# Kernel tuning notes

Measured on AMD Instinct MI355X. Metric: run time of the kernel, lower is better.

Reference implementation:

```python
import math
import jax
import jax.numpy as jnp
from jax import lax
import numpy as np

D_MODEL = 2048
BATCH = 4
SEQ = 4096
DEPTH = 2

HEAD_DIM = 128
D_FF = 5632
PLE_DIM = 256
ROPE_THETA = 10000.0
NORM_EPS = 1e-6
Q_BLOCK = 128
GATHER_Q_BLOCK = 64

A_HEADS = 8
A_QK_DIM = 64
A_V_DIM = 2 * A_QK_DIM
B_GROUPS = ((128, 1), (512, 4), (2048, 16))
B_HEADS_PER_GROUP = 4
B_HEADS = B_HEADS_PER_GROUP * len(B_GROUPS)
C_HEADS = 8
C_Q_LORA = 512
C_KV_LORA = 256
C_NOPE = 128
C_ROPE = 64
C_V = 128
D_HEADS = 8
MOBA_BLOCK = 256
MOBA_TOPK = 3

A_Q_WIDTH = A_HEADS * 2 * A_QK_DIM
A_V_WIDTH = A_HEADS * A_V_DIM
B_WIDTH = B_HEADS * HEAD_DIM
AB_SPLITS = (A_Q_WIDTH, A_Q_WIDTH, A_V_WIDTH, B_WIDTH, B_WIDTH, B_WIDTH)
AB_IN = sum(AB_SPLITS)
AB_OUT = A_V_WIDTH + B_HEADS_PER_GROUP * HEAD_DIM
D_WIDTH = D_HEADS * HEAD_DIM
CD_SPLITS = (C_Q_LORA, C_KV_LORA, C_ROPE, D_WIDTH, D_WIDTH, D_WIDTH)
CD_IN = sum(CD_SPLITS)
CD_OUT = C_HEADS * C_V + D_WIDTH


def rms_norm(x, gain):
    xf = x.astype(jnp.float32)
    xf = xf * lax.rsqrt(jnp.mean(xf * xf, axis=-1, keepdims=True) + NORM_EPS)
    return (xf * gain.astype(jnp.float32)).astype(x.dtype)


def rope_tables(seq, dim):
    inv = 1.0 / (ROPE_THETA ** (jnp.arange(0, dim, 2, dtype=jnp.float32) / dim))
    ang = jnp.arange(seq, dtype=jnp.float32)[:, None] * inv[None, :]
    return jnp.cos(ang), jnp.sin(ang)


def apply_rope(x, cos, sin):
    x1, x2 = jnp.split(x, 2, axis=-1)
    c = cos.astype(x.dtype)
    s = sin.astype(x.dtype)
    return jnp.concatenate([x1 * c - x2 * s, x2 * c + x1 * s], axis=-1)


def split_cols(z, sizes):
    return jnp.split(z, np.cumsum(sizes)[:-1].tolist(), axis=-1)


def swiglu(h, w_gu, w_down):
    g, u = jnp.split(h @ w_gu, 2, axis=-1)
    return (jax.nn.silu(g) * u) @ w_down


def sweep_query_blocks(block_fn, seq, block):
    out = lax.map(block_fn, jnp.arange(seq // block))
    n, b, h, t, d = out.shape
    return jnp.moveaxis(out, 0, 2).reshape(b, h, n * t, d)


def causal_attention(q, k, v, scale):
    s = q.shape[2]
    kpos = jnp.arange(s)

    def block(i):
        q0 = i * Q_BLOCK
        qb = lax.dynamic_slice_in_dim(q, q0, Q_BLOCK, axis=2)
        qpos = q0 + jnp.arange(Q_BLOCK)
        sc = jnp.einsum('bhqd,bhkd->bhqk', qb, k).astype(jnp.float32) * scale
        sc = jnp.where(kpos[None, :] <= qpos[:, None], sc, -jnp.inf)
        pr = jax.nn.softmax(sc, axis=-1).astype(v.dtype)
        return jnp.einsum('bhqk,bhkd->bhqd', pr, v)

    return sweep_query_blocks(block, s, Q_BLOCK)


def diff_attention(q, k, v, lam, scale):
    s = v.shape[2]
    kpos = jnp.arange(s)

    def block(i):
        q0 = i * Q_BLOCK
        qb = lax.dynamic_slice_in_dim(q, q0, Q_BLOCK, axis=3)
        qpos = q0 + jnp.arange(Q_BLOCK)
        sc = jnp.einsum('bhmqd,bhmkd->bhmqk', qb, k).astype(jnp.float32) * scale
        sc = jnp.where(kpos[None, :] <= qpos[:, None], sc, -jnp.inf)
        pr = jax.nn.softmax(sc, axis=-1)
        attn = (pr[:, :, 0] - lam * pr[:, :, 1]).astype(v.dtype)
        return jnp.einsum('bhqk,bhkd->bhqd', attn, v)

    return sweep_query_blocks(block, s, Q_BLOCK)


def dilated_window_attention(q, k, v):
    b, _, s, d = q.shape
    n_g = len(B_GROUPS)
    qg_all = q.reshape(b, n_g, B_HEADS_PER_GROUP, s, d)
    kg_all = k.reshape(b, n_g, B_HEADS_PER_GROUP, s, d)
    vg_all = v.reshape(b, n_g, B_HEADS_PER_GROUP, s, d)
    scale = d ** -0.5

    def block(i):
        q0 = i * GATHER_Q_BLOCK
        qpos = q0 + jnp.arange(GATHER_Q_BLOCK)
        outs, lses = [], []
        for g, (window, dil) in enumerate(B_GROUPS):
            n_keys = window // dil + 1
            idx = qpos[:, None] - dil * jnp.arange(n_keys)[None, :]
            valid = idx >= 0
            idx = jnp.maximum(idx, 0)
            qb = lax.dynamic_slice_in_dim(qg_all[:, g], q0, GATHER_Q_BLOCK, axis=2)
            kb = jnp.take(kg_all[:, g], idx, axis=2)
            vb = jnp.take(vg_all[:, g], idx, axis=2)
            sc = jnp.einsum('bhqd,bhqnd->bhqn', qb, kb).astype(jnp.float32) * scale
            sc = jnp.where(valid, sc, -jnp.inf)
            lse = jax.nn.logsumexp(sc, axis=-1)
            pr = jnp.exp(sc - lse[..., None]).astype(v.dtype)
            outs.append(jnp.einsum('bhqn,bhqnd->bhqd', pr, vb))
            lses.append(lse)
        wts = jax.nn.softmax(jnp.stack(lses), axis=0).astype(v.dtype)
        return jnp.einsum('gbhq,gbhqd->bhqd', wts, jnp.stack(outs))

    return sweep_query_blocks(block, s, GATHER_Q_BLOCK)


def moba_attention(q, k, v):
    b, h, s, d = q.shape
    scale = d ** -0.5
    n_blk = -(-s // MOBA_BLOCK)
    pad = n_blk * MOBA_BLOCK - s
    widths = ((0, 0), (0, 0), (0, pad), (0, 0))
    k_pad = jnp.pad(k, widths)
    v_pad = jnp.pad(v, widths)
    k_blocks = k_pad.reshape(b, h, n_blk, MOBA_BLOCK, d)
    v_blocks = v_pad.reshape(b, h, n_blk, MOBA_BLOCK, d)
    k_mean = jnp.mean(k_blocks.astype(jnp.float32), axis=3).astype(k.dtype)
    top_k = min(MOBA_TOPK, n_blk - 1)
    n_sel = top_k * MOBA_BLOCK
    b_idx = jnp.arange(b)[:, None, None, None]
    h_idx = jnp.arange(h)[None, :, None, None]

    def block(i):
        q0 = i * GATHER_Q_BLOCK
        qpos = q0 + jnp.arange(GATHER_Q_BLOCK)
        own = q0 // MOBA_BLOCK
        qb = lax.dynamic_slice_in_dim(q, q0, GATHER_Q_BLOCK, axis=2)
        k_own = lax.dynamic_slice_in_dim(k_pad, own * MOBA_BLOCK, MOBA_BLOCK, axis=2)
        v_own = lax.dynamic_slice_in_dim(v_pad, own * MOBA_BLOCK, MOBA_BLOCK, axis=2)
        kpos = own * MOBA_BLOCK + jnp.arange(MOBA_BLOCK)
        s_own = jnp.einsum('bhqd,bhkd->bhqk', qb, k_own).astype(jnp.float32) * scale
        s_own = jnp.where(kpos[None, :] <= qpos[:, None], s_own, -jnp.inf)
        if top_k == 0:
            pr = jax.nn.softmax(s_own, axis=-1).astype(v.dtype)
            return jnp.einsum('bhqk,bhkd->bhqd', pr, v_own)
        gate = jnp.einsum('bhqd,bhnd->bhqn', qb, k_mean).astype(jnp.float32)
        gate = jnp.where(jnp.arange(n_blk) < own, gate, -jnp.inf)
        _, sel = lax.top_k(gate, top_k)
        sel_ok = sel < own
        k_sel = k_blocks[b_idx, h_idx, sel]
        v_sel = v_blocks[b_idx, h_idx, sel].reshape(b, h, GATHER_Q_BLOCK, n_sel, d)
        s_sel = jnp.einsum('bhqd,bhqnld->bhqnl', qb, k_sel).astype(jnp.float32) * scale
        s_sel = jnp.where(sel_ok[..., None], s_sel, -jnp.inf).reshape(b, h, GATHER_Q_BLOCK, n_sel)
        pr = jax.nn.softmax(jnp.concatenate([s_sel, s_own], axis=-1), axis=-1).astype(v.dtype)
        return (jnp.einsum('bhqn,bhqnd->bhqd', pr[..., :n_sel], v_sel)
                + jnp.einsum('bhqk,bhkd->bhqd', pr[..., n_sel:], v_own))

    return sweep_query_blocks(block, s, GATHER_Q_BLOCK)


def ab_mixer(h, w_in, lam_params, subln, w_out, layer_idx, rope64, rope128):
    b, s, _ = h.shape
    qa, ka, va, qb, kb, vb = split_cols(h @ w_in, AB_SPLITS)
    qa = apply_rope(qa.reshape(b, s, A_HEADS, 2, A_QK_DIM).transpose(0, 2, 3, 1, 4), *rope64)
    ka = apply_rope(ka.reshape(b, s, A_HEADS, 2, A_QK_DIM).transpose(0, 2, 3, 1, 4), *rope64)
    va = va.reshape(b, s, A_HEADS, A_V_DIM).transpose(0, 2, 1, 3)
    lam_init = 0.8 - 0.6 * math.exp(-0.3 * layer_idx)
    lp = lam_params.astype(jnp.float32)
    lam = jnp.exp(jnp.sum(lp[0] * lp[1])) - jnp.exp(jnp.sum(lp[2] * lp[3])) + lam_init
    oa = diff_attention(qa, ka, va, lam, A_QK_DIM ** -0.5)
    oa = rms_norm(oa, subln) * (1.0 - lam_init)
    qb = apply_rope(qb.reshape(b, s, B_HEADS, HEAD_DIM).transpose(0, 2, 1, 3), *rope128)
    kb = apply_rope(kb.reshape(b, s, B_HEADS, HEAD_DIM).transpose(0, 2, 1, 3), *rope128)
    vb = vb.reshape(b, s, B_HEADS, HEAD_DIM).transpose(0, 2, 1, 3)
    ob = dilated_window_attention(qb, kb, vb)
    o = jnp.concatenate([oa, ob], axis=1).transpose(0, 2, 1, 3).reshape(b, s, AB_OUT)
    return o @ w_out


def cd_mixer(h, w_in, q_norm, w_uq, kv_norm, w_ukv, w_out, rope64, rope128):
    b, s, _ = h.shape
    c_q, c_kv, k_rope, qd, kd, vd = split_cols(h @ w_in, CD_SPLITS)
    qc = (rms_norm(c_q, q_norm) @ w_uq).reshape(b, s, C_HEADS, C_NOPE + C_ROPE).transpose(0, 2, 1, 3)
    kv = (rms_norm(c_kv, kv_norm) @ w_ukv).reshape(b, s, C_HEADS, C_NOPE + C_V).transpose(0, 2, 1, 3)
    k_rope = apply_rope(k_rope, *rope64)[:, None]
    qc = jnp.concatenate([qc[..., :C_NOPE], apply_rope(qc[..., C_NOPE:], *rope64)], axis=-1)
    kc = jnp.concatenate([kv[..., :C_NOPE], jnp.broadcast_to(k_rope, (b, C_HEADS, s, C_ROPE))], axis=-1)
    oc = causal_attention(qc, kc, kv[..., C_NOPE:], (C_NOPE + C_ROPE) ** -0.5)
    qd = apply_rope(qd.reshape(b, s, D_HEADS, HEAD_DIM).transpose(0, 2, 1, 3), *rope128)
    kd = apply_rope(kd.reshape(b, s, D_HEADS, HEAD_DIM).transpose(0, 2, 1, 3), *rope128)
    vd = vd.reshape(b, s, D_HEADS, HEAD_DIM).transpose(0, 2, 1, 3)
    od = moba_attention(qd, kd, vd)
    o = jnp.concatenate([oc, od], axis=1).transpose(0, 2, 1, 3).reshape(b, s, CD_OUT)
    return o @ w_out


def setup_inputs(seed: int = 0) -> dict:
    key = jax.random.key(seed)
    ks = jax.random.split(key, 20)
    n_even = (DEPTH + 1) // 2
    n_odd = DEPTH // 2
    f32 = jnp.float32

    def dense(k, shape):
        return jax.random.normal(k, shape, f32) * (shape[-2] ** -0.5)

    def gain(k, shape):
        return 1.0 + 0.02 * jax.random.normal(k, shape, f32)

    return {
        'x': jax.random.normal(ks[0], (BATCH, SEQ, D_MODEL), f32),
        'p': jax.random.normal(ks[1], (DEPTH, BATCH, SEQ, PLE_DIM), f32),
        'ffn_norm': gain(ks[2], (DEPTH, 2, D_MODEL)),
        'ffn_w_gu': dense(ks[3], (DEPTH, 2, D_MODEL, 2 * D_FF)),
        'ffn_w_down': dense(ks[4], (DEPTH, 2, D_FF, D_MODEL)),
        'mix_norm': gain(ks[5], (DEPTH, D_MODEL)),
        'ab_w_in': dense(ks[6], (n_even, D_MODEL, AB_IN)),
        'ab_lambda': 0.1 * jax.random.normal(ks[7], (n_even, 4, A_QK_DIM), f32),
        'ab_subln': gain(ks[8], (n_even, A_V_DIM)),
        'ab_w_out': dense(ks[9], (n_even, AB_OUT, D_MODEL)),
        'cd_w_in': dense(ks[10], (n_odd, D_MODEL, CD_IN)),
        'cd_q_norm': gain(ks[11], (n_odd, C_Q_LORA)),
        'cd_w_uq': dense(ks[12], (n_odd, C_Q_LORA, C_HEADS * (C_NOPE + C_ROPE))),
        'cd_kv_norm': gain(ks[13], (n_odd, C_KV_LORA)),
        'cd_w_ukv': dense(ks[14], (n_odd, C_KV_LORA, C_HEADS * (C_NOPE + C_V))),
        'cd_w_out': dense(ks[15], (n_odd, CD_OUT, D_MODEL)),
        'ple_norm': gain(ks[16], (DEPTH, D_MODEL)),
        'ple_w_gate': dense(ks[17], (DEPTH, D_MODEL, D_MODEL)),
# ... rest of the reference not shown
```

## Files before the change

kernel.hip:

```cpp
#include <hip/hip_runtime.h>
#include <hip/hip_cooperative_groups.h>
#include <cstdio>
#include <cstdint>
#include <cmath>
namespace cg = cooperative_groups;
namespace pg8 {
#define PG8_LAS __attribute__((address_space(3)))
typedef unsigned short bf16_t;
typedef short bf16x8 __attribute__((ext_vector_type(8)));
typedef float f32x4 __attribute__((ext_vector_type(4)));
typedef unsigned u32x4 __attribute__((ext_vector_type(4)));
constexpr int BM = 256, BK = 64, HALF = 128, HTB = HALF * BK * 2  , STAGE_BYTES = 8 * HTB, NXCD = 8, WGM = 8;

__host__ __device__ __forceinline__ int lds_byte(int r, int c) { const int st = (r >> 4) * 2 + (c >> 5), rr = r & 15, cc = c & 31, ob = rr * 64 + cc * 2; return st * 1024 + (ob ^ (((ob >> 9) & 1) << 5)); }
__host__ __device__ __forceinline__ void stage_rc(int b, int& R, int& C) { const int st = b / 1024, sb = b % 1024, swz = sb ^ (((sb >> 9) & 1) << 5); R = (st >> 1) * 16 + swz / 64; C = (st & 1) * 32 + (swz % 64) / 2; }
__host__ __device__ __forceinline__ int perm32(int rho) { const int n = rho >> 4, i = rho & 15; return 8 * (i >> 2) + 4 * n + (i & 3); }

struct Unit { int pm, pn; };
struct Gemm { const bf16_t* A; const bf16_t* Bt; int M, N, K; };

struct StaticOrder {
    int nM, nN, nwg, G, c;
    __host__ __device__ void init(int M, int N, int G_, int c_) { nM = M / BM; nN = N / BM; nwg = nM * nN; G = G_; c = c_; }
    __host__ __device__ bool next(int i, Unit& u) const {
// ... 82 lines not shown
        for (int ai = 0; ai < 2; ++ai)
#pragma unroll
            for (int m = 0; m < 4; ++m) { const int row = row0 + ai * HALF + m * 16; bf16_t* rowp = O + (size_t)row * ldc + col0; const float rsc = tab[wr * 64 + fr + ai * HALF + m * 16];
                const f32x4 g0 = acc[ai][0][m][0] * rsc, g1 = acc[ai][0][m][1] * rsc, u0 = acc[ai][1][m][0] * rsc, u1 = acc[ai][1][m][1] * rsc;
                u32x4 w;
                w.x = cvt_pk_bf16(silu_mul(g0[0], u0[0]), silu_mul(g0[1], u0[1])); w.y = cvt_pk_bf16(silu_mul(g0[2], u0[2]), silu_mul(g0[3], u0[3]));
                w.z = cvt_pk_bf16(silu_mul(g1[0], u1[0]), silu_mul(g1[1], u1[1])); w.w = cvt_pk_bf16(silu_mul(g1[2], u1[2]), silu_mul(g1[3], u1[3]));
                *(u32x4*)(rowp) = w; }
    }
};
__device__ __forceinline__ void publish_row(const f32x4 (&xn)[2][2], bf16_t* xbrow, float* ssrow, int fq, int lane) {
    typedef unsigned u32x2 __attribute__((ext_vector_type(2)));
    float q = 0.f;
#pragma unroll
    for (int bj = 0; bj < 2; ++bj)
#pragma unroll
        for (int n = 0; n < 2; ++n) { const f32x4 v = xn[bj][n]; q += (v[0] * v[0] + v[1] * v[1]) + (v[2] * v[2] + v[3] * v[3]);
            u32x2 w; w.x = cvt_pk_bf16(v[0], v[1]); w.y = cvt_pk_bf16(v[2], v[3]); *(u32x2*)(xbrow + bj * HALF + n * 16) = w; }
    q += __int_as_float(__builtin_amdgcn_ds_bpermute((lane ^ 16) << 2, __float_as_int(q)));
    q += __int_as_float(__builtin_amdgcn_ds_bpermute((lane ^ 32) << 2, __float_as_int(q)));
    if (fq == 0) *ssrow = q;
}
constexpr int EPI_DP = 3;
struct EpiResidual {
    static constexpr bool PERM = false, AFTER_DRAIN = false;
    bf16_t* S; float* ss; int ldc; float alpha;
    __device__ __forceinline__ void operator()(const f32x4 (&acc)[2][2][4][2], const Unit& u, int wr, int wc, int fr, int fq) const {
        typedef unsigned u32x2 __attribute__((ext_vector_type(2)));
        const int row0 = u.pm * BM + wr * 64 + fr; const int col0 = u.pn * BM + wc * 32 + 4 * fq; const int lane = fq * 16 + fr;
        u32x2 xv[2][2], xnext[2][2];
#pragma unroll
        for (int bj = 0; bj < 2; ++bj)
#pragma unroll
            for (int n = 0; n < 2; ++n) xnext[bj][n] = *(const u32x2*)(S + (size_t)row0 * ldc + col0 + bj * HALF + n * 16);
#pragma unroll
        for (int r = 0; r < 8; ++r) { const int ai = r >> 2, m = r & 3; const int row = row0 + ai * HALF + m * 16;
#pragma unroll
            for (int bj = 0; bj < 2; ++bj)
#pragma unroll
                for (int n = 0; n < 2; ++n) xv[bj][n] = xnext[bj][n];
            if (r < 7) { const int rown = row0 + ((r + 1) >> 2) * HALF + ((r + 1) & 3) * 16;
#pragma unroll
                for (int bj = 0; bj < 2; ++bj)
#pragma unroll
                    for (int n = 0; n < 2; ++n) xnext[bj][n] = *(const u32x2*)(S + (size_t)rown * ldc + col0 + bj * HALF + n * 16); }
            f32x4 xn[2][2];
#pragma unroll
            for (int bj = 0; bj < 2; ++bj)
#pragma unroll
                for (int n = 0; n < 2; ++n) { const u32x2 w = xv[bj][n]; f32x4 xo; xo[0] = __uint_as_float(w.x << 16); xo[1] = __uint_as_float(w.x & 0xffff0000u); xo[2] = __uint_as_float(w.y << 16); xo[3] = __uint_as_float(w.y & 0xffff0000u);
                    xn[bj][n] = xo + acc[ai][bj][m][n] * alpha; }
            publish_row(xn, S + (size_t)row * ldc + col0, ss + (size_t)row * 32 + u.pn * 4 + wc, fq, lane); }
    }
};
struct EpiGate {
    static constexpr bool PERM = false, AFTER_DRAIN = false;
    const bf16_t* Sin; const bf16_t* T; bf16_t* Sout; float* ss; const float* rs; int ldc;
    __device__ __forceinline__ void operator()(const f32x4 (&acc)[2][2][4][2], const Unit& u, int wr, int wc, int fr, int fq) const {
        typedef unsigned u32x2 __attribute__((ext_vector_type(2)));
        const int row0 = u.pm * BM + wr * 64 + fr; const int col0 = u.pn * BM + wc * 32 + 4 * fq; const int lane = fq * 16 + fr;
        stats_table(rs, u.pm * BM, (wr * 4 + wc) * 64 + lane); const lds_f32* tab = stats_tab();
        u32x2 xv[2][2], xnext[2][2], tv[2][2], tnext[2][2];
#pragma unroll
        for (int bj = 0; bj < 2; ++bj)
#pragma unroll
            for (int n = 0; n < 2; ++n) { const size_t o_ = (size_t)row0 * ldc + col0 + bj * HALF + n * 16; xnext[bj][n] = *(const u32x2*)(Sin + o_); tnext[bj][n] = *(const u32x2*)(T + o_); }
#pragma unroll
        for (int r = 0; r < 8; ++r) { const int ai = r >> 2, m = r & 3; const int row = row0 + ai * HALF + m * 16; const size_t off = (size_t)row * ldc + col0; const float rsc = tab[wr * 64 + fr + ai * HALF + m * 16];
#pragma unroll
            for (int bj = 0; bj < 2; ++bj)
#pragma unroll
                for (int n = 0; n < 2; ++n) { xv[bj][n] = xnext[bj][n]; tv[bj][n] = tnext[bj][n]; }
            if (r < 7) { const int rown = row0 + ((r + 1) >> 2) * HALF + ((r + 1) & 3) * 16;
#pragma unroll
                for (int bj = 0; bj < 2; ++bj)
#pragma unroll
                    for (int n = 0; n < 2; ++n) { const size_t o_ = (size_t)rown * ldc + col0 + bj * HALF + n * 16; xnext[bj][n] = *(const u32x2*)(Sin + o_); tnext[bj][n] = *(const u32x2*)(T + o_); } }
            f32x4 xn[2][2];
#pragma unroll
            for (int bj = 0; bj < 2; ++bj)
#pragma unroll
                for (int n = 0; n < 2; ++n) { const f32x4 a = acc[ai][bj][m][n] * rsc; const u32x2 t2 = tv[bj][n], x2 = xv[bj][n];
                    f32x4 t, xo; t[0] = __uint_as_float(t2.x << 16); t[1] = __uint_as_float(t2.x & 0xffff0000u); t[2] = __uint_as_float(t2.y << 16); t[3] = __uint_as_float(t2.y & 0xffff0000u);
                    xo[0] = __uint_as_float(x2.x << 16); xo[1] = __uint_as_float(x2.x & 0xffff0000u); xo[2] = __uint_as_float(x2.y << 16); xo[3] = __uint_as_float(x2.y & 0xffff0000u);
                    f32x4 o;
#pragma unroll
                    for (int e_ = 0; e_ < 4; ++e_) o[e_] = xo[e_] + __builtin_amdgcn_rcpf(1.0f + __expf(-a[e_])) * t[e_];
                    xn[bj][n] = o; }
            publish_row(xn, Sout + off, ss + (size_t)row * 32 + u.pn * 4 + wc, fq, lane); }
    }
};
__device__ __forceinline__ int fresh_lane() { unsigned o_ = ~0u; asm volatile("" : "+s"(o_)); return (int)__builtin_amdgcn_mbcnt_hi(o_, __builtin_amdgcn_mbcnt_lo(o_, 0u)); }
template <class Epi, class Sched, bool ALIGN_EPI = false, bool SP2 = false>
__device__ __forceinline__ void gemm_phase(PG8_LAS unsigned char* lds, const Gemm g, const Sched& S, const Epi& E, const int wid) {
    const int lane = fresh_lane(), tid = wid * 64 + lane, wr = wid >> 2, wc = wid & 3;
    const int K = g.K, nt = K / BK;
    unsigned voffA[2], voffB[2];
#pragma unroll
    for (int i = 0; i < 2; ++i) { int R, C; stage_rc(tid * 16 + i * 8192, R, C); const int Rb = Epi::PERM ? ((R & ~31) + perm32(R & 31)) : R;
        voffA[i] = (unsigned)(R * K + C) * 2u; voffB[i] = (unsigned)(Rb * K + C) * 2u; }
    const size_t kstep = (size_t)(BK * 2);
    const size_t hstep = (size_t)HALF * K * 2;
    const size_t tstep = 2 * hstep;
    const unsigned ldsw = (unsigned)wid * 1024u;
    const int aoff = lds_byte(wr * 64 + (lane & 15), (lane >> 4) * 8), boff = lds_byte(wc * 32 + (lane & 15), (lane >> 4) * 8);
#define PG8_SA(b, h) (((b) * 2 + (h)) * HTB)
#define PG8_SB(b, h) ((4 + (b) * 2 + (h)) * HTB)
#define PG8_STAGE(bufoff, gbase, voff) do { _Pragma("unroll") for (int _i = 0; _i < 2; ++_i) \
        __builtin_amdgcn_global_load_lds((const unsigned*)((const char*)(gbase) + (voff)[_i]), (PG8_LAS unsigned*)(lds + (bufoff) + ldsw + _i * 8192), 16, 0, 0); } while (0)
#define PG8_LDA(dst, b, h) do { _Pragma("unroll") for (int m = 0; m < 4; ++m) _Pragma("unroll") for (int k = 0; k < 2; ++k) dst[m][k] = *(const PG8_LAS bf16x8*)(lds + PG8_SA(b, h) + aoff + m * 2048 + k * 1024); } while (0)
#define PG8_LDB(dst, b, h) do { _Pragma("unroll") for (int n = 0; n < 2; ++n) _Pragma("unroll") for (int k = 0; k < 2; ++k) dst[n][k] = *(const PG8_LAS bf16x8*)(lds + PG8_SB(b, h) + boff + n * 2048 + k * 1024); } while (0)
#define PG8_MMA(ai, bj, At, Bt) do { __builtin_amdgcn_s_setprio(1); _Pragma("unroll") for (int m = 0; m < 4; ++m) _Pragma("unroll") for (int n = 0; n < 2; ++n) _Pragma("unroll") for (int k = 0; k < 2; ++k) \
// ... 275 lines not shown
            asm volatile("s_waitcnt vmcnt(0)" ::: "memory");
        } else {
            XB_SPIN(xb_ld(&bar[XB_XGEN(b.x)]) == gen, bar);
            __builtin_amdgcn_fence(__ATOMIC_ACQUIRE, "agent");
            asm volatile("s_waitcnt vmcnt(0)" ::: "memory");
        }
    }
    __syncthreads();
}

typedef short bf16x8 __attribute__((ext_vector_type(8)));
typedef float f32x16 __attribute__((ext_vector_type(16)));
#define MFMA32(a, b, c) __builtin_amdgcn_mfma_f32_32x32x16_bf16((a), (b), (c), 0, 0, 0)
__device__ __forceinline__ int crow(int i, int hi) { return (i & 3) + 8 * (i >> 2) + 4 * hi; }
__device__ __forceinline__ unsigned cvtpk(float lo, float hi) { typedef float f2_t __attribute__((ext_vector_type(2))); typedef __bf16 b2_t __attribute__((ext_vector_type(2)));
    f2_t v = {lo, hi}; b2_t b = __builtin_convertvector(v, b2_t); return __builtin_bit_cast(unsigned, b); }

struct CtlCausal { static constexpr bool PAIR = true; int qw, r32, hi; bool moba; int own; unsigned selmask;
    __device__ __forceinline__ bool need(int kv0) const {
        if (kv0 > qw) return false;
        if (!moba) return true;
        const int blk = kv0 >> 8; if (blk == own) return true;
        return __ballot(((selmask >> blk) & 1u) != 0u) != 0ull; }
    __device__ __forceinline__ void range(int kvS, int& lo, int& shi) const { lo = 0; int nn = ((qw - kvS) >> 5) + 1; nn = nn < 0 ? 0 : (nn > 4 ? 4 : nn);
        if (moba) { const int blk = kvS >> 8; if (blk != own && __ballot(((selmask >> blk) & 1u) != 0u) == 0ull) nn = 0; }
        shi = nn; }
    __device__ __forceinline__ void mask(f32x16& s, int kv0) const {
        if (kv0 == qw) {
#pragma unroll
            for (int i = 0; i < 16; ++i) if (crow(i, hi) > r32) s[i] = -INFINITY; }
        if (moba) { const int blk = kv0 >> 8; const bool keep = (blk == own) || (((selmask >> blk) & 1u) != 0u);
#pragma unroll
            for (int i = 0; i < 16; ++i) s[i] = keep ? s[i] : -INFINITY; } } };
struct CtlDil { static constexpr bool PAIR = false; int qw, r32, hi, window, dilm1;
    __device__ __forceinline__ bool need(int kv0) const { return (kv0 + 31 >= qw - window) && (kv0 <= qw + 31); }
    __device__ __forceinline__ void range(int kvS, int& lo, int& shi) const {
        const int t = qw - window - 31 - kvS, u = qw + 31 - kvS;
        lo = t <= 0 ? 0 : ((t + 31) >> 5); lo = lo > 4 ? 4 : lo;
        shi = u < 0 ? 0 : ((u >> 5) + 1); shi = shi > 4 ? 4 : shi; }
    __device__ __forceinline__ void mask(f32x16& s, int kv0) const {
        const int d0 = (qw + r32) - kv0 - 4 * hi;
#pragma unroll
        for (int i = 0; i < 16; ++i) { const int dlt = d0 - ((i & 3) + 8 * (i >> 2)); const bool ok = (dlt >= 0) && (dlt <= window) && ((dlt & dilm1) == 0); s[i] = ok ? s[i] : -INFINITY; } } };

__device__ __forceinline__ void att_softmax(f32x16& s, float sc, float& m, float& l, f32x16 (&o)[4], bf16x8& pf0, bf16x8& pf1) {
    float mx = fmaxf(fmaxf(s[0], s[1]), fmaxf(s[2], s[3]));
#pragma unroll
    for (int i = 4; i < 16; i += 4) mx = fmaxf(mx, fmaxf(fmaxf(s[i], s[i + 1]), fmaxf(s[i + 2], s[i + 3])));
    mx = half_max(mx);
    const float mnew = fmaxf(m, mx * sc);
    const float msafe = (mnew == -INFINITY) ? 0.f : mnew;
    const float alpha = __builtin_amdgcn_exp2f(m - msafe);
    m = mnew;
    float rs0 = 0.f, rs1 = 0.f;
#pragma unroll
    for (int i = 0; i < 16; i += 2) { s[i] = __builtin_amdgcn_exp2f(s[i] * sc - msafe); s[i + 1] = __builtin_amdgcn_exp2f(s[i + 1] * sc - msafe); rs0 += s[i]; rs1 += s[i + 1]; }
    l = l * alpha + (rs0 + rs1);
    if (__builtin_amdgcn_ballot_w64(alpha != 1.0f) != 0ull) {
#pragma unroll
        for (int db = 0; db < 4; ++db) o[db] = o[db] * alpha; }
    v4u pw0, pw1;
    pw0.x = cvtpk(s[0], s[1]); pw0.y = cvtpk(s[2], s[3]); pw0.z = cvtpk(s[4], s[5]); pw0.w = cvtpk(s[6], s[7]);
// ... 60 lines not shown
                for (int s_ = 0; s_ < 2; ++s_)
#pragma unroll
                    for (int db = 0; db < 4; ++db) { const LAS v2u* p0 = (const LAS v2u*)(vbase + sb * 64 + db * 32 * 136 + s_ * 32); const v2u al = p0[0], ah = p0[2]; av[s_ * 4 + db] = (v4u){al.x, al.y, ah.x, ah.y}; }
                if (KPRE && sb == 0 && nB) {
#pragma unroll
                    for (int c = 0; c < NC; ++c) kf[c] = *(const LAS bf16x8*)(kbase + 32 * Gm::KSTRIDE + c * 32); }
                __builtin_amdgcn_sched_barrier(0);
                bf16x8 pa0, pa1;
                ctl.mask(s, sb ? kvB : kvA); att_softmax(s, sc, m, l, o, pa0, pa1);
                __builtin_amdgcn_sched_barrier(0);
#pragma unroll
                for (int s_ = 0; s_ < 2; ++s_)
#pragma unroll
                    for (int db = 0; db < 4; ++db) o[db] = MFMA32(__builtin_bit_cast(bf16x8, av[s_ * 4 + db]), s_ ? pa1 : pa0, o[db]);
                __builtin_amdgcn_sched_barrier(0);
            }
        }
        if (j + 1 < nstages) WGA_WRITE(buf ^ 1);
        __syncthreads();
    }
#undef WGA_LOAD
#undef WGA_WRITE
}
template <int NC, class Ctl>
__device__ __forceinline__ void wg_attention128(LAS unsigned char* lds, const bf16* k1, int ldk1, const bf16* vt, int tok0, int kvpos0, int nstages,
        const bf16x8 (&qf)[NC], float sc, const Ctl& ctl, f32x16 (&o)[4], float& m, float& l, int tid, int r32, int hi) {
    constexpr int CPR = 2 * NC, SK = 128, KSTRIDE = CPR * 16 + 16, KBYTES = SK * KSTRIDE, VSTRIDE = SK * 2 + 8, VBYTES = 128 * VSTRIDE, BUF = KBYTES + VBYTES, KCH = CPR * SK / 512, VCPR = SK / 8, VCH = 128 * VCPR / 512;
    static_assert(2 * BUF <= 143360 - 2048, "two stages must fit below the barrier / stats words at the top of LDS");
    v4u kreg[KCH], vreg[VCH];
#define WGB_LOAD(tok) do { const char* kb1_ = (const char*)(k1 + (size_t)(tok) * ldk1); const char* vb_ = (const char*)(vt + (tok)); \
        _Pragma("unroll") for (int i_ = 0; i_ < KCH; ++i_) { const int id_ = tid + 512 * i_, row_ = id_ / CPR, c_ = id_ % CPR; kreg[i_] = *(const v4u*)(kb1_ + (size_t)(unsigned)((row_ * ldk1 + c_ * 8) * 2)); } \
        _Pragma("unroll") for (int i_ = 0; i_ < VCH; ++i_) { const int id_ = tid + 512 * i_, row_ = id_ / VCPR, c_ = id_ % VCPR; vreg[i_] = *(const v4u*)(vb_ + (size_t)(unsigned)((row_ * VTP + c_ * 8) * 2)); } } while (0)
#define WGB_WRITE(buf) do { \
        _Pragma("unroll") for (int i_ = 0; i_ < KCH; ++i_) { const int id_ = tid + 512 * i_, row_ = id_ / CPR, c_ = id_ % CPR; *(LAS v4u*)(lds + (buf) * BUF + row_ * KSTRIDE + c_ * 16) = kreg[i_]; } \
        _Pragma("unroll") for (int i_ = 0; i_ < VCH; ++i_) { const int id_ = tid + 512 * i_, row_ = id_ / VCPR, c_ = id_ % VCPR; LAS v2u* d_ = (LAS v2u*)(lds + (buf) * BUF + KBYTES + row_ * VSTRIDE + c_ * 16); \
            d_[0] = (v2u){vreg[i_].x, vreg[i_].y}; d_[1] = (v2u){vreg[i_].z, vreg[i_].w}; } } while (0)
#pragma unroll
    for (int c = 0; c < NC; ++c) asm volatile("" :: "v"(qf[c]));
    WGB_LOAD(tok0); WGB_WRITE(0);
    __syncthreads();
#pragma unroll 1
    for (int j = 0; j < nstages; ++j) {
        const int buf = j & 1;
        if (j + 1 < nstages) WGB_LOAD(tok0 + SK * (j + 1));
        const int kvS = kvpos0 + SK * j;
        int lo, shi; ctl.range(kvS, lo, shi);
        const LAS unsigned char* kbase = lds + buf * BUF + r32 * KSTRIDE + hi * 16;
        const LAS unsigned char* vbase = lds + buf * BUF + KBYTES + r32 * VSTRIDE + 8 * hi;
        constexpr bool KPRE = (NC <= 4);
        bf16x8 kf[NC];
        if (KPRE && lo < shi) {
#pragma unroll
            for (int c = 0; c < NC; ++c) kf[c] = *(const LAS bf16x8*)(kbase + lo * 32 * KSTRIDE + c * 32);
        }
#pragma unroll 1
        for (int sb = lo; sb < shi; ++sb) {
            if (!KPRE) {
#pragma unroll
                for (int c = 0; c < NC; ++c) kf[c] = *(const LAS bf16x8*)(kbase + sb * 32 * KSTRIDE + c * 32); }
            f32x16 s;
#pragma unroll
            for (int i = 0; i < 16; ++i) s[i] = 0.f;
#pragma unroll
            for (int c = 0; c < NC; ++c) s = MFMA32(kf[c], qf[c], s);
            __builtin_amdgcn_sched_barrier(0);
            v4u av[8];
#pragma unroll
            for (int s_ = 0; s_ < 2; ++s_)
#pragma unroll
                for (int db = 0; db < 4; ++db) { const LAS v2u* p0 = (const LAS v2u*)(vbase + sb * 64 + db * 32 * VSTRIDE + s_ * 32); const v2u al = p0[0], ah = p0[2]; av[s_ * 4 + db] = (v4u){al.x, al.y, ah.x, ah.y}; }
            if (KPRE) { const int sn_ = (sb + 1 < shi) ? sb + 1 : sb;
#pragma unroll
              for (int c = 0; c < NC; ++c) kf[c] = *(const LAS bf16x8*)(kbase + sn_ * 32 * KSTRIDE + c * 32); }
            __builtin_amdgcn_sched_barrier(0);
            bf16x8 pa0, pa1;
            ctl.mask(s, kvS + 32 * sb); att_softmax(s, sc, m, l, o, pa0, pa1);
            __builtin_amdgcn_sched_barrier(0);
#pragma unroll
            for (int s_ = 0; s_ < 2; ++s_)
#pragma unroll
                for (int db = 0; db < 4; ++db) o[db] = MFMA32(__builtin_bit_cast(bf16x8, av[s_ * 4 + db]), s_ ? pa1 : pa0, o[db]);
            __builtin_amdgcn_sched_barrier(0);
        }
        if (j + 1 < nstages) WGB_WRITE(buf ^ 1);
        __syncthreads();
    }
#undef WGB_LOAD
#undef WGB_WRITE
}
__device__ __forceinline__ void rope_frag_pair(bf16x8& a, bf16x8& b, const float* cs, const float* sn) {
    const v4u ua = __builtin_bit_cast(v4u, a), ub = __builtin_bit_cast(v4u, b);
    const f32x4 c0 = *(const f32x4*)cs, c1 = *(const f32x4*)(cs + 4), s0 = *(const f32x4*)sn, s1 = *(const f32x4*)(sn + 4);
    const float x1[8] = {bflo(ua.x), bfhi(ua.x), bflo(ua.y), bfhi(ua.y), bflo(ua.z), bfhi(ua.z), bflo(ua.w), bfhi(ua.w)};
    const float x2[8] = {bflo(ub.x), bfhi(ub.x), bflo(ub.y), bfhi(ub.y), bflo(ub.z), bfhi(ub.z), bflo(ub.w), bfhi(ub.w)};
// ... 202 lines not shown
                const int pos = m & (SEQ - 1); bf16* zr = Z + (size_t)m * CD_INP;
                small_norm(zr, 512, ap->in[11], CQN + (size_t)m * 512, lane);
                small_norm(zr + 512, 256, ap->in[13], CKVN + (size_t)m * 256, lane);
                if (lane < 4) { const int c8 = lane * 8; rope8(zr + 768 + c8, 32, cos64 + pos * 32 + c8, sin64 + pos * 32 + c8); }
#pragma unroll
                for (int ch = lane; ch < 128; ch += 64) { const int hd = ch >> 3, c8 = (ch & 7) * 8; rope8(zr + 832 + hd * 128 + c8, 64, cos128 + pos * 64 + c8, sin128 + pos * 64 + c8); }
            }
        } else if (code == 6) {
            const float lamA = wave_sum(ap->in[7][lane] * ap->in[7][64 + lane], lane), lamB = wave_sum(ap->in[7][128 + lane] * ap->in[7][192 + lane], lane);
            const float lam = __expf(lamA) - __expf(lamB) + 0.2f;
            const int r32 = lane & 31, hi = lane >> 5;
            float* STASH = (float*)(ap->ws + WS_T);
#pragma unroll 1
            for (int u_ = vcu; u_ < 512 * PROBE_REP_A; u_ += G) { const int u = u_ & 511;
                int bh, qb; wg_unit_map(u, bh, qb);
                const int b = bh >> 3, h = bh & 7, tokb = b * SEQ, q0 = qb * 256, qw = q0 + 32 * wave;
                const bf16* vt = (const bf16*)(ap->ws + WS_VTA) + (size_t)(h * 128) * VTP;
                f32x16 o[4]; float m_, l_;
#pragma unroll 1
                for (int mp = 0; mp < 2; ++mp) {
                    bf16x8 qf[4]; load_qf<4>(qf, Z + (size_t)(tokb + qw + r32) * AB_IN + h * 128 + mp * 64, hi);
                    zero_state(o, m_, l_);
                    CtlCausal ctl{qw, r32, hi, false, 0, 0u};
                    wg_attention128<4, CtlCausal>(lds, Z + 1024 + h * 128 + mp * 64, AB_IN, vt, tokb, 0, (q0 + 256) >> 7, qf, 0.125f * 1.4426950408889634f, ctl, o, m_, l_, tid, r32, hi);
                    const float inv = 1.0f / half_sum(l_);
                    float* srow = STASH + (size_t)(tokb + qw + r32) * 1024 + h * 128;
                    if (mp == 0) stash_o(o, inv, srow, hi);
                    else {
                        float ss = 0.f;
#pragma unroll
                        for (int db = 0; db < 4; ++db)
#pragma unroll
                            for (int ig = 0; ig < 4; ++ig) { const f32x4 o1 = *(const f32x4*)(srow + db * 32 + ig * 8 + 4 * hi);
#pragma unroll
                                for (int e = 0; e < 4; ++e) { const float a = o1[e] - lam * (o[db][4 * ig + e] * inv); o[db][4 * ig + e] = a; ss += a * a; } }
                        ss = half_sum(ss);
                        const float rstd = rsqrtf(ss * (1.f / 128.f) + EPS) * 0.8f;
                        bf16* orow = O + (size_t)(tokb + qw + r32) * AB_OUT + h * 128;
#pragma unroll
                        for (int db = 0; db < 4; ++db)
#pragma unroll
                            for (int ig = 0; ig < 4; ++ig) { const f32x4 gn = *(const f32x4*)(ap->in[8] + db * 32 + ig * 8 + 4 * hi); v2u w;
                                w.x = cvtpk(o[db][4 * ig] * rstd * gn.x, o[db][4 * ig + 1] * rstd * gn.y); w.y = cvtpk(o[db][4 * ig + 2] * rstd * gn.z, o[db][4 * ig + 3] * rstd * gn.w);
                                *(v2u*)(orow + db * 32 + ig * 8 + 4 * hi) = w; }
                    }
                }
            }
#pragma unroll 1
            for (int u_ = vcu; u_ < 256 * PROBE_REP_B; u_ += G) { const int u = u_ & 255;
                const int b = u >> 6, hh = (u >> 4) & 3, qb = u & 15, tokb = b * SEQ, q0 = qb * 256, qw = q0 + 32 * wave;
                f32x16 o[4]; float m_, l_; zero_state(o, m_, l_);
#pragma unroll 1
                for (int g = 0; g < 3; ++g) {
                    const int hd = g * 4 + hh, dil = 1 << (2 * g), window = 128 << (2 * g);
                    const int kvs = (q0 > window) ? q0 - window : 0, nst = (q0 + 256 - kvs) >> 6;
                    bf16x8 qf[8]; load_qf<8>(qf, Z + (size_t)(tokb + qw + r32) * AB_IN + 3072 + hd * 128, hi);
                    CtlDil ctl{qw, r32, hi, window, dil - 1};
                    wg_attention128<8, CtlDil>(lds, Z + 4608 + hd * 128, AB_IN, (const bf16*)(ap->ws + WS_VTB) + (size_t)(hd * 128) * VTP, tokb + kvs, kvs, (q0 + 256 - kvs) >> 7, qf, 0.08838834764831845f * 1.4426950408889634f, ctl, o, m_, l_, tid, r32, hi);
                }
                store_o(o, l_, O + (size_t)(tokb + qw + r32) * AB_OUT + 1024 + hh * 128, hi);
            }
        } else if (code == 14) {
#pragma unroll 1
            for (int u_ = vcu; u_ < 512 * PROBE_REP_C; u_ += G) { const int u = u_ & 511;
                int bh, qb; wg_unit_map(u, bh, qb);
                const int ln_ = pg8::fresh_lane(), r32 = ln_ & 31, hi = ln_ >> 5, tid = wave * 64 + ln_;
                const int b = bh >> 3, h = bh & 7, tokb = b * SEQ, q0 = qb * 256, qw = q0 + 32 * wave;
                bf16x8 qf[12]; load_qf<12>(qf, QC + (size_t)(tokb + qw + r32) * 1536 + h * 192, hi);
                { const int pos = qw + r32;
                  rope_frag_pair(qf[8], qf[10], cos64 + pos * 32 + 8 * hi, sin64 + pos * 32 + 8 * hi); rope_frag_pair(qf[9], qf[11], cos64 + pos * 32 + 16 + 8 * hi, sin64 + pos * 32 + 16 + 8 * hi); }
                f32x16 o[4]; float m_, l_; zero_state(o, m_, l_);
                CtlCausal ctl{qw, r32, hi, false, 0, 0u};
                wg_attention<8, 4, CtlCausal>(lds, KV + h * 128, KV_LD, Z + 768, CD_INP, (const bf16*)(ap->ws + WS_VTC) + (size_t)(h * 128) * VTP, tokb, 0, (q0 + 256) >> 6, qf, 0.07216878364870322f * 1.4426950408889634f, ctl, o, m_, l_, tid, r32, hi);
                store_o(o, l_, O + (size_t)(tokb + qw + r32) * CD_OUT + h * 128, hi);
            }
#pragma unroll 1
            for (int u_ = vcu; u_ < 512 * PROBE_REP_D; u_ += G) { const int u = u_ & 511;
                int bh, qb; wg_unit_map(u, bh, qb);
                const int ln_ = pg8::fresh_lane(), r32 = ln_ & 31, hi = ln_ >> 5, tid = wave * 64 + ln_;
                const int b = bh >> 3, h = bh & 7, tokb = b * SEQ, q0 = qb * 256, qw = q0 + 32 * wave, own = qb;
                const bf16* qrow = Z + (size_t)(tokb + qw + r32) * CD_INP + 832 + h * 128;
// ... 5 lines not shown
                for (int d0 = 0; d0 < 128; d0 += 8) {
                    const v4u qw4 = *(const v4u*)(qrow + d0);
                    const float q8[8] = {bflo(qw4.x), bfhi(qw4.x), bflo(qw4.y), bfhi(qw4.y), bflo(qw4.z), bfhi(qw4.z), bflo(qw4.w), bfhi(qw4.w)};
#pragma unroll
                    for (int j = 0; j < 8; ++j) { const f32x4 k0 = *(const f32x4*)(km + j * 128 + d0), k1 = *(const f32x4*)(km + j * 128 + d0 + 4);
                        g8[j] += q8[0] * k0.x + q8[1] * k0.y + q8[2] * k0.z + q8[3] * k0.w + q8[4] * k1.x + q8[5] * k1.y + q8[6] * k1.z + q8[7] * k1.w; }
                }
                float G16[16];
#pragma unroll
                for (int j = 0; j < 8; ++j) { float glo, ghi; half_pair(g8[j], glo, ghi); G16[j] = glo; G16[8 + j] = ghi; }
#pragma unroll
                for (int n = 0; n < 16; ++n) G16[n] = (n < own) ? G16[n] : -INFINITY;
                unsigned selmask = 0u;
#pragma unroll
                for (int k = 0; k < 3; ++k) { float best = -INFINITY; int bi = -1;
#pragma unroll
                    for (int n = 0; n < 16; ++n) if (G16[n] > best) { best = G16[n]; bi = n; }
                    if (bi >= 0) selmask |= 1u << bi;
#pragma unroll
                    for (int n = 0; n < 16; ++n) G16[n] = (n == bi) ? -INFINITY : G16[n]; }
                bf16x8 qf[8]; load_qf<8>(qf, qrow, hi);
                f32x16 o[4]; float m_, l_; zero_state(o, m_, l_);
                CtlCausal ctl{qw, r32, hi, true, own, selmask};
                wg_attention128<8, CtlCausal>(lds, Z + 1856 + h * 128, CD_INP, (const bf16*)(ap->ws + WS_VTD) + (size_t)(h * 128) * VTP, tokb, 0, (q0 + 256) >> 7, qf, 0.08838834764831845f * 1.4426950408889634f, ctl, o, m_, l_, tid, r32, hi);
                store_o(o, l_, O + (size_t)(tokb + qw + r32) * CD_OUT + 1024 + h * 128, hi);
            }
        } else {
            for (int m = gw; m < M; m += ngw) { const float sv = (lane < 32) ? SS[(size_t)8 * SS_SITE + (size_t)m * 32 + lane] : 0.f; final_norm_row((const bf16*)(ap->ws + WS_H) + (size_t)m * D, X + (size_t)m * D, ap->in[19], wave_sum(sv, lane), lane); }
        }
#ifdef PROBE_DUP_MASK
        if (((PROBE_DUP_MASK >> code) & 1u) && rep_ == 0) { rep_ = 1; __syncthreads(); continue; }
        rep_ = 0;
#endif
        if (step == 0) { grid.sync(); (void)xcd_barrier_post((unsigned*)ap->ws, bst); }
        else if (step != NSTEPS - 1) { XcdBarrier xb; xb.bar = (unsigned*)ap->ws; xb.x = xb_xcc_id(); xb.st = bst; xcd_barrier(xb); }

        ++step;
    }
}

#undef X
#undef H
#undef HOTHER
#undef ACT
#undef Z
#undef O
#undef T
// ... 31 lines not shown
```

Baseline: 6.677 ms.

## Widen residual/gate epilogue accesses to 16B and route dilated attention to generic path

The residual and gated-PLE GEMM epilogues switch to a permuted accumulator layout (PERM=true) so each lane loads and stores 8 contiguous bf16 values with one 16-byte access instead of two 8-byte accesses. Separately, the dilated sliding-window attention moves from the 128-key-stage kernel with range clipping back to the generic 64-key-stage kernel. The 128-stage kernel is specialised to causal control only, dropping the range() hooks. This trades fewer, wider memory transactions in the epilogue against possibly different staging efficiency for dilated attention.

Result: no change. 6.576 ms (-1.5%).

```diff
diff --git a/kernel.hip b/kernel.hip
--- a/kernel.hip
+++ b/kernel.hip
@@ -128,72 +128,64 @@
     if (fq == 0) *ssrow = q;
 }
 constexpr int EPI_DP = 3;
+__device__ __forceinline__ void publish_row_p(const f32x4 (&xn)[2][2], bf16_t* xbrow, float* ssrow, int fq, int lane) {
+    float q = 0.f;
+#pragma unroll
+    for (int bj = 0; bj < 2; ++bj) { const f32x4 v0 = xn[bj][0], v1 = xn[bj][1];
+        q += ((v0[0] * v0[0] + v0[1] * v0[1]) + (v0[2] * v0[2] + v0[3] * v0[3])) + ((v1[0] * v1[0] + v1[1] * v1[1]) + (v1[2] * v1[2] + v1[3] * v1[3]));
+        u32x4 w; w.x = cvt_pk_bf16(v0[0], v0[1]); w.y = cvt_pk_bf16(v0[2], v0[3]); w.z = cvt_pk_bf16(v1[0], v1[1]); w.w = cvt_pk_bf16(v1[2], v1[3]); *(u32x4*)(xbrow + bj * HALF) = w; }
+    q += __int_as_float(__builtin_amdgcn_ds_bpermute((lane ^ 16) << 2, __float_as_int(q)));
+    q += __int_as_float(__builtin_amdgcn_ds_bpermute((lane ^ 32) << 2, __float_as_int(q)));
+    if (fq == 0) *ssrow = q;
+}
+__device__ __forceinline__ void unpack8(const u32x4 w, f32x4& a, f32x4& b) {
+    a[0] = __uint_as_float(w.x << 16); a[1] = __uint_as_float(w.x & 0xffff0000u); a[2] = __uint_as_float(w.y << 16); a[3] = __uint_as_float(w.y & 0xffff0000u);
+    b[0] = __uint_as_float(w.z << 16); b[1] = __uint_as_float(w.z & 0xffff0000u); b[2] = __uint_as_float(w.w << 16); b[3] = __uint_as_float(w.w & 0xffff0000u);
+}
 struct EpiResidual {
-    static constexpr bool PERM = false, AFTER_DRAIN = false;
+    static constexpr bool PERM = true, AFTER_DRAIN = false;
     bf16_t* S; float* ss; int ldc; float alpha;
     __device__ __forceinline__ void operator()(const f32x4 (&acc)[2][2][4][2], const Unit& u, int wr, int wc, int fr, int fq) const {
-        typedef unsigned u32x2 __attribute__((ext_vector_type(2)));
-        const int row0 = u.pm * BM + wr * 64 + fr; const int col0 = u.pn * BM + wc * 32 + 4 * fq; const int lane = fq * 16 + fr;
-        u32x2 xv[2][2], xnext[2][2];
-#pragma unroll
-        for (int bj = 0; bj < 2; ++bj)
-#pragma unroll
-            for (int n = 0; n < 2; ++n) xnext[bj][n] = *(const u32x2*)(S + (size_t)row0 * ldc + col0 + bj * HALF + n * 16);
+        const int row0 = u.pm * BM + wr * 64 + fr; const int col0 = u.pn * BM + wc * 32 + 8 * fq; const int lane = fq * 16 + fr;
+        u32x4 xv[2], xnext[2];
+#pragma unroll
+        for (int bj = 0; bj < 2; ++bj) xnext[bj] = *(const u32x4*)(S + (size_t)row0 * ldc + col0 + bj * HALF);
 #pragma unroll
         for (int r = 0; r < 8; ++r) { const int ai = r >> 2, m = r & 3; const int row = row0 + ai * HALF + m * 16;
 #pragma unroll
-            for (int bj = 0; bj < 2; ++bj)
-#pragma unroll
-                for (int n = 0; n < 2; ++n) xv[bj][n] = xnext[bj][n];
+            for (int bj = 0; bj < 2; ++bj) xv[bj] = xnext[bj];
             if (r < 7) { const int rown = row0 + ((r + 1) >> 2) * HALF + ((r + 1) & 3) * 16;
 #pragma unroll
-                for (int bj = 0; bj < 2; ++bj)
-#pragma unroll
-                    for (int n = 0; n < 2; ++n) xnext[bj][n] = *(const u32x2*)(S + (size_t)rown * ldc + col0 + bj * HALF + n * 16); }
+                for (int bj = 0; bj < 2; ++bj) xnext[bj] = *(const u32x4*)(S + (size_t)rown * ldc + col0 + bj * HALF); }
             f32x4 xn[2][2];
 #pragma unroll
-            for (int bj = 0; bj < 2; ++bj)
-#pragma unroll
-                for (int n = 0; n < 2; ++n) { const u32x2 w = xv[bj][n]; f32x4 xo; xo[0] = __uint_as_float(w.x << 16); xo[1] = __uint_as_float(w.x & 0xffff0000u); xo[2] = __uint_as_float(w.y << 16); xo[3] = __uint_as_float(w.y & 0xffff0000u);
-                    xn[bj][n] = xo + acc[ai][bj][m][n] * alpha; }
-            publish_row(xn, S + (size_t)row * ldc + col0, ss + (size_t)row * 32 + u.pn * 4 + wc, fq, lane); }
+            for (int bj = 0; bj < 2; ++bj) { f32x4 a, b; unpack8(xv[bj], a, b); xn[bj][0] = a + acc[ai][bj][m][0] * alpha; xn[bj][1] = b + acc[ai][bj][m][1] * alpha; }
+            publish_row_p(xn, S + (size_t)row * ldc + col0, ss + (size_t)row * 32 + u.pn * 4 + wc, fq, lane); }
     }
 };
 struct EpiGate {
-    static constexpr bool PERM = false, AFTER_DRAIN = false;
+    static constexpr bool PERM = true, AFTER_DRAIN = false;
     const bf16_t* Sin; const bf16_t* T; bf16_t* Sout; float* ss; const float* rs; int ldc;
     __device__ __forceinline__ void operator()(const f32x4 (&acc)[2][2][4][2], const Unit& u, int wr, int wc, int fr, int fq) const {
-        typedef unsigned u32x2 __attribute__((ext_vector_type(2)));
-        const int row0 = u.pm * BM + wr * 64 + fr; const int col0 = u.pn * BM + wc * 32 + 4 * fq; const int lane = fq * 16 + fr;
+        const int row0 = u.pm * BM + wr * 64 + fr; const int col0 = u.pn * BM + wc * 32 + 8 * fq; const int lane = fq * 16 + fr;
         stats_table(rs, u.pm * BM, (wr * 4 + wc) * 64 + lane); const lds_f32* tab = stats_tab();
-        u32x2 xv[2][2], xnext[2][2], tv[2][2], tnext[2][2];
-#pragma unroll
-        for (int bj = 0; bj < 2; ++bj)
-#pragma unroll
-            for (int n = 0; n < 2; ++n) { const size_t o_ = (size_t)row0 * ldc + col0 + bj * HALF + n * 16; xnext[bj][n] = *(const u32x2*)(Sin + o_); tnext[bj][n] = *(const u32x2*)(T + o_); }
+        u32x4 xv[2], xnext[2], tv[2], tnext[2];
+#pragma unroll
+        for (int bj = 0; bj < 2; ++bj) { const size_t o_ = (size_t)row0 * ldc + col0 + bj * HALF; xnext[bj] = *(const u32x4*)(Sin + o_); tnext[bj] = *(const u32x4*)(T + o_); }
 #pragma unroll
         for (int r = 0; r < 8; ++r) { const int ai = r >> 2, m = r & 3; const int row = row0 + ai * HALF + m * 16; const size_t off = (size_t)row * ldc + col0; const float rsc = tab[wr * 64 + fr + ai * HALF + m * 16];
 #pragma unroll
-            for (int bj = 0; bj < 2; ++bj)
-#pragma unroll
-                for (int n = 0; n < 2; ++n) { xv[bj][n] = xnext[bj][n]; tv[bj][n] = tnext[bj][n]; }
+            for (int bj = 0; bj < 2; ++bj) { xv[bj] = xnext[bj]; tv[bj] = tnext[bj]; }
             if (r < 7) { const int rown = row0 + ((r + 1) >> 2) * HALF + ((r + 1) & 3) * 16;
 #pragma unroll
-                for (int bj = 0; bj < 2; ++bj)
-#pragma unroll
-                    for (int n = 0; n < 2; ++n) { const size_t o_ = (size_t)rown * ldc + col0 + bj * HALF + n * 16; xnext[bj][n] = *(const u32x2*)(Sin + o_); tnext[bj][n] = *(const u32x2*)(T + o_); } }
+                for (int bj = 0; bj < 2; ++bj) { const size_t o_ = (size_t)rown * ldc + col0 + bj * HALF; xnext[bj] = *(const u32x4*)(Sin + o_); tnext[bj] = *(const u32x4*)(T + o_); } }
             f32x4 xn[2][2];
 #pragma unroll
-            for (int bj = 0; bj < 2; ++bj)
-#pragma unroll
-                for (int n = 0; n < 2; ++n) { const f32x4 a = acc[ai][bj][m][n] * rsc; const u32x2 t2 = tv[bj][n], x2 = xv[bj][n];
-                    f32x4 t, xo; t[0] = __uint_as_float(t2.x << 16); t[1] = __uint_as_float(t2.x & 0xffff0000u); t[2] = __uint_as_float(t2.y << 16); t[3] = __uint_as_float(t2.y & 0xffff0000u);
-                    xo[0] = __uint_as_float(x2.x << 16); xo[1] = __uint_as_float(x2.x & 0xffff0000u); xo[2] = __uint_as_float(x2.y << 16); xo[3] = __uint_as_float(x2.y & 0xffff0000u);
-                    f32x4 o;
-#pragma unroll
-                    for (int e_ = 0; e_ < 4; ++e_) o[e_] = xo[e_] + __builtin_amdgcn_rcpf(1.0f + __expf(-a[e_])) * t[e_];
-                    xn[bj][n] = o; }
-            publish_row(xn, Sout + off, ss + (size_t)row * 32 + u.pn * 4 + wc, fq, lane); }
+            for (int bj = 0; bj < 2; ++bj) { f32x4 xa, xb, ta, tb; unpack8(xv[bj], xa, xb); unpack8(tv[bj], ta, tb);
+                const f32x4 a0 = acc[ai][bj][m][0] * rsc, a1 = acc[ai][bj][m][1] * rsc;
+#pragma unroll
+                for (int e_ = 0; e_ < 4; ++e_) { xn[bj][0][e_] = xa[e_] + __builtin_amdgcn_rcpf(1.0f + __expf(-a0[e_])) * ta[e_]; xn[bj][1][e_] = xb[e_] + __builtin_amdgcn_rcpf(1.0f + __expf(-a1[e_])) * tb[e_]; } }
+            publish_row_p(xn, Sout + off, ss + (size_t)row * 32 + u.pn * 4 + wc, fq, lane); }
     }
 };
 __device__ __forceinline__ int fresh_lane() { unsigned o_ = ~0u; asm volatile("" : "+s"(o_)); return (int)__builtin_amdgcn_mbcnt_hi(o_, __builtin_amdgcn_mbcnt_lo(o_, 0u)); }
@@ -515,9 +507,6 @@
         if (!moba) return true;
         const int blk = kv0 >> 8; if (blk == own) return true;
         return __ballot(((selmask >> blk) & 1u) != 0u) != 0ull; }
-    __device__ __forceinline__ void range(int kvS, int& lo, int& shi) const { lo = 0; int nn = ((qw - kvS) >> 5) + 1; nn = nn < 0 ? 0 : (nn > 4 ? 4 : nn);
-        if (moba) { const int blk = kvS >> 8; if (blk != own && __ballot(((selmask >> blk) & 1u) != 0u) == 0ull) nn = 0; }
-        shi = nn; }
     __device__ __forceinline__ void mask(f32x16& s, int kv0) const {
         if (kv0 == qw) {
 #pragma unroll
@@ -527,10 +516,6 @@
             for (int i = 0; i < 16; ++i) s[i] = keep ? s[i] : -INFINITY; } } };
 struct CtlDil { static constexpr bool PAIR = false; int qw, r32, hi, window, dilm1;
     __device__ __forceinline__ bool need(int kv0) const { return (kv0 + 31 >= qw - window) && (kv0 <= qw + 31); }
-    __device__ __forceinline__ void range(int kvS, int& lo, int& shi) const {
-        const int t = qw - window - 31 - kvS, u = qw + 31 - kvS;
-        lo = t <= 0 ? 0 : ((t + 31) >> 5); lo = lo > 4 ? 4 : lo;
-        shi = u < 0 ? 0 : ((u >> 5) + 1); shi = shi > 4 ? 4 : shi; }
     __device__ __forceinline__ void mask(f32x16& s, int kv0) const {
         const int d0 = (qw + r32) - kv0 - 4 * hi;
 #pragma unroll
@@ -637,9 +622,9 @@
 #undef WGA_LOAD
 #undef WGA_WRITE
 }
-template <int NC, class Ctl>
-__device__ __forceinline__ void wg_attention128(LAS unsigned char* lds, const bf16* k1, int ldk1, const bf16* vt, int tok0, int kvpos0, int nstages,
-        const bf16x8 (&qf)[NC], float sc, const Ctl& ctl, f32x16 (&o)[4], float& m, float& l, int tid, int r32, int hi) {
+template <int NC>
+__device__ __forceinline__ void wg_attention128(LAS unsigned char* lds, const bf16* k1, int ldk1, const bf16* vt, int tok0, int nstages,
+        const bf16x8 (&qf)[NC], float sc, const CtlCausal& ctl, f32x16 (&o)[4], float& m, float& l, int tid, int r32, int hi) {
     constexpr int CPR = 2 * NC, SK = 128, KSTRIDE = CPR * 16 + 16, KBYTES = SK * KSTRIDE, VSTRIDE = SK * 2 + 8, VBYTES = 128 * VSTRIDE, BUF = KBYTES + VBYTES, KCH = CPR * SK / 512, VCPR = SK / 8, VCH = 128 * VCPR / 512;
     static_assert(2 * BUF <= 143360 - 2048, "two stages must fit below the barrier / stats words at the top of LDS");
     v4u kreg[KCH], vreg[VCH];
@@ -658,18 +643,19 @@
     for (int j = 0; j < nstages; ++j) {
         const int buf = j & 1;
         if (j + 1 < nstages) WGB_LOAD(tok0 + SK * (j + 1));
-        const int kvS = kvpos0 + SK * j;
-        int lo, shi; ctl.range(kvS, lo, shi);
+        const int kvS = SK * j;
+        int nn = ((ctl.qw - kvS) >> 5) + 1; nn = nn < 0 ? 0 : (nn > 4 ? 4 : nn);
+        if (ctl.moba) { const int blk = kvS >> 8; if (blk != ctl.own && __ballot(((ctl.selmask >> blk) & 1u) != 0u) == 0ull) nn = 0; }
         const LAS unsigned char* kbase = lds + buf * BUF + r32 * KSTRIDE + hi * 16;
         const LAS unsigned char* vbase = lds + buf * BUF + KBYTES + r32 * VSTRIDE + 8 * hi;
         constexpr bool KPRE = (NC <= 4);
         bf16x8 kf[NC];
-        if (KPRE && lo < shi) {
-#pragma unroll
-            for (int c = 0; c < NC; ++c) kf[c] = *(const LAS bf16x8*)(kbase + lo * 32 * KSTRIDE + c * 32);
+        if (KPRE && nn > 0) {
+#pragma unroll
+            for (int c = 0; c < NC; ++c) kf[c] = *(const LAS bf16x8*)(kbase + c * 32);
         }
 #pragma unroll 1
-        for (int sb = lo; sb < shi; ++sb) {
+        for (int sb = 0; sb < nn; ++sb) {
             if (!KPRE) {
 #pragma unroll
                 for (int c = 0; c < NC; ++c) kf[c] = *(const LAS bf16x8*)(kbase + sb * 32 * KSTRIDE + c * 32); }
@@ -684,7 +670,7 @@
             for (int s_ = 0; s_ < 2; ++s_)
 #pragma unroll
                 for (int db = 0; db < 4; ++db) { const LAS v2u* p0 = (const LAS v2u*)(vbase + sb * 64 + db * 32 * VSTRIDE + s_ * 32); const v2u al = p0[0], ah = p0[2]; av[s_ * 4 + db] = (v4u){al.x, al.y, ah.x, ah.y}; }
-            if (KPRE) { const int sn_ = (sb + 1 < shi) ? sb + 1 : sb;
+            if (KPRE) { const int sn_ = (sb + 1 < nn) ? sb + 1 : sb;
 #pragma unroll
               for (int c = 0; c < NC; ++c) kf[c] = *(const LAS bf16x8*)(kbase + sn_ * 32 * KSTRIDE + c * 32); }
             __builtin_amdgcn_sched_barrier(0);
@@ -933,7 +919,7 @@
                     bf16x8 qf[4]; load_qf<4>(qf, Z + (size_t)(tokb + qw + r32) * AB_IN + h * 128 + mp * 64, hi);
                     zero_state(o, m_, l_);
                     CtlCausal ctl{qw, r32, hi, false, 0, 0u};
-                    wg_attention128<4, CtlCausal>(lds, Z + 1024 + h * 128 + mp * 64, AB_IN, vt, tokb, 0, (q0 + 256) >> 7, qf, 0.125f * 1.4426950408889634f, ctl, o, m_, l_, tid, r32, hi);
+                    wg_attention128<4>(lds, Z + 1024 + h * 128 + mp * 64, AB_IN, vt, tokb, (q0 + 256) >> 7, qf, 0.125f * 1.4426950408889634f, ctl, o, m_, l_, tid, r32, hi);
                     const float inv = 1.0f / half_sum(l_);
                     float* srow = STASH + (size_t)(tokb + qw + r32) * 1024 + h * 128;
                     if (mp == 0) stash_o(o, inv, srow, hi);
@@ -967,7 +953,7 @@
                     const int kvs = (q0 > window) ? q0 - window : 0, nst = (q0 + 256 - kvs) >> 6;
                     bf16x8 qf[8]; load_qf<8>(qf, Z + (size_t)(tokb + qw + r32) * AB_IN + 3072 + hd * 128, hi);
                     CtlDil ctl{qw, r32, hi, window, dil - 1};
-                    wg_attention128<8, CtlDil>(lds, Z + 4608 + hd * 128, AB_IN, (const bf16*)(ap->ws + WS_VTB) + (size_t)(hd * 128) * VTP, tokb + kvs, kvs, (q0 + 256 - kvs) >> 7, qf, 0.08838834764831845f * 1.4426950408889634f, ctl, o, m_, l_, tid, r32, hi);
+                    wg_attention<8, 0, CtlDil>(lds, Z + 4608 + hd * 128, AB_IN, nullptr, 0, (const bf16*)(ap->ws + WS_VTB) + (size_t)(hd * 128) * VTP, tokb + kvs, kvs, nst, qf, 0.08838834764831845f * 1.4426950408889634f, ctl, o, m_, l_, tid, r32, hi);
                 }
                 store_o(o, l_, O + (size_t)(tokb + qw + r32) * AB_OUT + 1024 + hh * 128, hi);
             }
@@ -1019,7 +1005,7 @@
                 bf16x8 qf[8]; load_qf<8>(qf, qrow, hi);
                 f32x16 o[4]; float m_, l_; zero_state(o, m_, l_);
                 CtlCausal ctl{qw, r32, hi, true, own, selmask};
-                wg_attention128<8, CtlCausal>(lds, Z + 1856 + h * 128, CD_INP, (const bf16*)(ap->ws + WS_VTD) + (size_t)(h * 128) * VTP, tokb, 0, (q0 + 256) >> 7, qf, 0.08838834764831845f * 1.4426950408889634f, ctl, o, m_, l_, tid, r32, hi);
+                wg_attention128<8>(lds, Z + 1856 + h * 128, CD_INP, (const bf16*)(ap->ws + WS_VTD) + (size_t)(h * 128) * VTP, tokb, (q0 + 256) >> 7, qf, 0.08838834764831845f * 1.4426950408889634f, ctl, o, m_, l_, tid, r32, hi);
                 store_o(o, l_, O + (size_t)(tokb + qw + r32) * CD_OUT + 1024 + h * 128, hi);
             }
         } else {
```
